# Kernel tuning notes

Hardware: AMD Instinct MI355X
Metric: run time of the kernel (lower is better)

## Reference

```python
import math
import jax
import jax.numpy as jnp
from jax import lax
import numpy as np

D_MODEL = 1024
BATCH = 4
SEQ = 4096
DEPTH = 1
DEC_BATCH = 32
DEC_SEQ = 1
PAST_LEN = 16384
PAGE_SIZE = 128

D_MIX = D_MODEL
HEAD_DIM = 64
D_NSA = D_MIX // 2
N_HEADS = D_NSA // HEAD_DIM
N_KV = N_HEADS // 4
HPG = N_HEADS // N_KV
CMP_BLOCK = 32
CMP_STRIDE = 16
CMP_HIDDEN = HEAD_DIM
SEL_BLOCK = 64
TOP_N = 16
WINDOW = 512
Q_BLOCK = 128
D_RET = D_MIX - D_NSA
N_RET_HEADS = 4
DV_RET = D_RET // N_RET_HEADS
DK_RET = DV_RET // 2
RET_CHUNK = 128
ROPE_BASE = 10000.0
EPS = 1e-6
NEG = -1e30
FORCE = 1e4
KV_W = N_KV * HEAD_DIM
COLS = (D_NSA, KV_W, KV_W, KV_W, KV_W, KV_W, KV_W, 3 * N_HEADS, D_NSA,
        N_RET_HEADS * DK_RET, N_RET_HEADS * DK_RET, D_RET, D_RET)
D_IN = sum(COLS)
SPLITS = tuple(int(v) for v in np.cumsum(COLS)[:-1])


def rmsnorm(x, g):
    xf = x.astype(jnp.float32)
    y = xf * lax.rsqrt(jnp.mean(xf * xf, axis=-1, keepdims=True) + EPS)
    return (y * g.astype(jnp.float32)).astype(x.dtype)


def masked_softmax(s, mask):
    p = jax.nn.softmax(jnp.where(mask, s, NEG), axis=-1)
    return jnp.where(mask, p, 0.0)


def rotary(x, pos):
    xf = x.astype(jnp.float32)
    half = xf.shape[-1] // 2
    freqs = ROPE_BASE ** (-jnp.arange(half, dtype=jnp.float32) / half)
    ang = pos.astype(jnp.float32)[:, None] * freqs[None, :]
    cos = jnp.cos(ang)[None, :, None, :]
    sin = jnp.sin(ang)[None, :, None, :]
    x1, x2 = xf[..., :half], xf[..., half:]
    return jnp.concatenate([x1 * cos - x2 * sin, x1 * sin + x2 * cos], axis=-1)


def pad_rows(x, mult):
    extra = (-x.shape[1]) % mult
    return jnp.pad(x, ((0, 0), (0, extra)) + ((0, 0),) * (x.ndim - 2))


def gather_pages(cache, page_table):
    rows = cache[page_table]
    return rows.reshape(page_table.shape[0], -1, *cache.shape[2:])


def compress(x, pe, w1, w2):
    b, l = x.shape[:2]
    n_chunk = l // CMP_STRIDE
    span = CMP_BLOCK // CMP_STRIDE
    n_cmp = n_chunk - span + 1
    ch = x.reshape(b, n_chunk, CMP_STRIDE, N_KV, HEAD_DIM)
    blocks = jnp.concatenate([ch[:, o:o + n_cmp] for o in range(span)], axis=2)
    h = jax.nn.silu(jnp.einsum('bnlgd,ldf->bngf', blocks + pe[:, None, :], w1))
    return jnp.einsum('bngf,fd->bngd', h, w2)


def nsa_block(q, q_pos, kc, vc, ks_blk, vs_blk, kw, vw, kw_pos, gates):
    f32 = jnp.float32
    scale = HEAD_DIM ** -0.5
    q = q.astype(f32)
    b, nq = q.shape[:2]
    n_cmp, n_sel = kc.shape[1], ks_blk.shape[1]
    t = q_pos[:, None]
    c_end = jnp.arange(n_cmp, dtype=jnp.int32) * CMP_STRIDE + CMP_BLOCK - 1
    c_mask = (c_end[None, :] <= t)[None, :, None, None, :]
    s_c = jnp.einsum('bqghd,bngd->bqghn', q, kc.astype(f32)) * scale
    p_c = masked_softmax(s_c, c_mask)
    o_c = jnp.einsum('bqghn,bngd->bqghd', p_c, vc.astype(f32))
    ratio = SEL_BLOCK // CMP_STRIDE
    span = CMP_BLOCK // CMP_STRIDE
    imp = jnp.pad(p_c.sum(axis=3), ((0, 0), (0, 0), (0, 0), (span - 1, ratio * n_sel - n_cmp)))
    imp_t = imp[..., span - 1:span - 1 + ratio * n_sel]
    for n in range(1, span):
        imp_t = imp_t + imp[..., span - 1 - n:span - 1 - n + ratio * n_sel]
    imp_s = imp_t.reshape(b, nq, N_KV, n_sel, ratio).sum(axis=-1)
    blk = jnp.arange(n_sel, dtype=jnp.int32)[None, :]
    jt = (q_pos // SEL_BLOCK)[:, None]
    s_valid = blk * SEL_BLOCK <= t
    forced = (blk == 0) | (blk == jt) | (blk == jt - 1)
    score = jnp.where(s_valid[None, :, None, :], jnp.where(forced[None, :, None, :], FORCE, imp_s), NEG)
    k_eff = min(TOP_N, n_sel)
    _, idx = lax.top_k(score, k_eff)
    b_i = jnp.arange(b)[:, None, None, None]
    g_i = jnp.arange(N_KV)[None, None, :, None]
    ks_sel = ks_blk.transpose(0, 3, 1, 2, 4)[b_i, g_i, idx]
    vs_sel = vs_blk.transpose(0, 3, 1, 2, 4)[b_i, g_i, idx]
    kpos = idx[..., None] * SEL_BLOCK + jnp.arange(SEL_BLOCK, dtype=jnp.int32)
    s_mask = (kpos <= q_pos[None, :, None, None, None]).reshape(b, nq, N_KV, 1, k_eff * SEL_BLOCK)
    s_s = jnp.einsum('bqghd,bqgksd->bqghks', q, ks_sel.astype(f32)) * scale
    s_s = s_s.reshape(b, nq, N_KV, HPG, k_eff * SEL_BLOCK)
    p_s = masked_softmax(s_s, s_mask).reshape(b, nq, N_KV, HPG, k_eff, SEL_BLOCK)
    o_s = jnp.einsum('bqghks,bqgksd->bqghd', p_s, vs_sel.astype(f32))
    kp = kw_pos[None, :]
    w_mask = ((kp <= t) & (kp > t - WINDOW) & (kp >= 0))[None, :, None, None, :]
    s_w = jnp.einsum('bqghd,bwgd->bqghw', q, kw.astype(f32)) * scale
    p_w = masked_softmax(s_w, w_mask)
    o_w = jnp.einsum('bqghw,bwgd->bqghd', p_w, vw.astype(f32))
    g = gates.astype(f32)
    return g[..., 0:1] * o_c + g[..., 1:2] * o_s + g[..., 2:3] * o_w


def retention(q, k, v, s0):
    b, l = q.shape[:2]
    cl = math.gcd(l, RET_CHUNK)
    n = l // cl
    log_g = jnp.log(1.0 - 2.0 ** (-5.0 - jnp.arange(N_RET_HEADS, dtype=jnp.float32)))
    i = jnp.arange(cl, dtype=jnp.float32)
    diff = i[:, None] - i[None, :]
    d_in = jnp.where(diff >= 0, jnp.exp(log_g[:, None, None] * jnp.maximum(diff, 0.0)), 0.0)
    xi = jnp.exp(log_g[None, :] * (i[:, None] + 1.0))
    zeta = jnp.exp(log_g[None, :] * (cl - 1.0 - i[:, None]))
    g_c = jnp.exp(log_g * cl)

    def chunks(a):
        return a.reshape(b, n, cl, *a.shape[2:]).swapaxes(0, 1)

    def step(s, inp):
        qc, kc, vc = inp
        a = jnp.einsum('bihd,bjhd->bhij', qc, kc) * d_in
        o = jnp.einsum('bhij,bjhe->bihe', a, vc) + jnp.einsum('bihd,bhde->bihe', qc, s) * xi[None, :, :, None]
        s = s * g_c[None, :, None, None] + jnp.einsum('bjhd,bjhe->bhde', kc * zeta[None, :, :, None], vc)
        return s, o

    s, o = lax.scan(step, s0, (chunks(q), chunks(k), chunks(v)))
    return o.swapaxes(0, 1).reshape(b, l, N_RET_HEADS, DV_RET), s


def mix_inputs(x, c, g_norm, w_ada, b_ada, w_in, g_q, g_ks, g_kw):
    b, l = x.shape[:2]
    shift, scale, gate = jnp.split(jax.nn.silu(c) @ w_ada + b_ada, 3, axis=-1)
    h = rmsnorm(x, g_norm) * (1.0 + scale[:, None, :]) + shift[:, None, :]
    q, kc, vc, ks, vs, kw, vw, br, g_a, rq, rk, rv, g_r = jnp.split(h @ w_in, SPLITS, axis=-1)

    def kv(a):
        return a.reshape(b, l, N_KV, HEAD_DIM)

    q = rmsnorm(q.reshape(b, l, N_HEADS, HEAD_DIM), g_q).reshape(b, l, N_KV, HPG, HEAD_DIM)
    br = jax.nn.sigmoid(br).reshape(b, l, N_KV, HPG, 3)
    return (gate, q, kv(kc), kv(vc), rmsnorm(kv(ks), g_ks), kv(vs), rmsnorm(kv(kw), g_kw), kv(vw), br, g_a,
            rq.reshape(b, l, N_RET_HEADS, DK_RET), rk.reshape(b, l, N_RET_HEADS, DK_RET),
            rv.reshape(b, l, N_RET_HEADS, DV_RET), g_r)


def mix_outputs(x, gate, o_nsa, g_a, o_ret, g_r, g_ret, w_out):
    b, l = x.shape[:2]
    y_a = o_nsa.reshape(b, l, D_NSA).astype(x.dtype) * jax.nn.silu(g_a)
    y_r = rmsnorm(o_ret, g_ret).reshape(b, l, D_RET).astype(x.dtype) * jax.nn.silu(g_r)
    return x + gate[:, None, :] * (jnp.concatenate([y_a, y_r], axis=-1) @ w_out)


def prompt_layer(x, c, W):
    (g_norm, w_ada, b_ada, w_in, g_q, g_kc, g_ks, g_kw, pe_ck, w_ck1, w_ck2,
     pe_cv, w_cv1, w_cv2, g_ret, w_out) = W
    b, l = x.shape[:2]
    pos = jnp.arange(l, dtype=jnp.int32)
    (gate, q, kc_raw, vc_raw, ks, vs, kw, vw, br, g_a, rq, rk, rv, g_r) = mix_inputs(
        x, c, g_norm, w_ada, b_ada, w_in, g_q, g_ks, g_kw)
    kc = rmsnorm(compress(kc_raw, pe_ck, w_ck1, w_ck2), g_kc)
    vc = compress(vc_raw, pe_cv, w_cv1, w_cv2)
    ks_blk = ks.reshape(b, l // SEL_BLOCK, SEL_BLOCK, N_KV, HEAD_DIM)
    vs_blk = vs.reshape(b, l // SEL_BLOCK, SEL_BLOCK, N_KV, HEAD_DIM)
    pad_w = ((0, 0), (WINDOW, 0), (0, 0), (0, 0))
    kw_pad = jnp.pad(kw, pad_w)
    vw_pad = jnp.pad(vw, pad_w)
    qb = min(Q_BLOCK, l)

    def q_block(i):
        s0 = i * qb
        return nsa_block(lax.dynamic_slice_in_dim(q, s0, qb, axis=1),
                         s0 + jnp.arange(qb, dtype=jnp.int32), kc, vc, ks_blk, vs_blk,
                         lax.dynamic_slice_in_dim(kw_pad, s0, WINDOW + qb, axis=1),
                         lax.dynamic_slice_in_dim(vw_pad, s0, WINDOW + qb, axis=1),
                         s0 - WINDOW + jnp.arange(WINDOW + qb, dtype=jnp.int32),
                         lax.dynamic_slice_in_dim(br, s0, qb, axis=1))

    o_nsa = lax.map(q_block, jnp.arange(l // qb, dtype=jnp.int32))
    o_nsa = o_nsa.swapaxes(0, 1).reshape(b, l, N_KV, HPG, HEAD_DIM)
    s_init = jnp.zeros((b, N_RET_HEADS, DK_RET, DV_RET), jnp.float32)
    o_ret, s_ret = retention(rotary(rq, pos), rotary(rk, pos) * DK_RET ** -0.5, rv.astype(jnp.float32), s_init)
    y = mix_outputs(x, gate, o_nsa, g_a, o_ret, g_r, g_ret, w_out)
    keep = min(WINDOW, l)
    return y, (jnp.stack([kc_raw, vc_raw], axis=2), jnp.stack([ks, vs], axis=2),
               jnp.stack([kw[:, l - keep:], vw[:, l - keep:]], axis=2), s_ret.astype(x.dtype))


def sample_layer(x, c, cache_cmp, cache_slc, state_win, state_ret, page_table, W):
    (g_norm, w_ada, b_ada, w_in, g_q, g_kc, g_ks, g_kw, pe_ck, w_ck1, w_ck2,
     pe_cv, w_cv1, w_cv2, g_ret, w_out) = W
    b, l = x.shape[:2]
    pos = PAST_LEN + jnp.arange(l, dtype=jnp.int32)
    (gate, q, kc_raw, vc_raw, ks, vs, kw, vw, br, g_a, rq, rk, rv, g_r) = mix_inputs(
        x, c, g_norm, w_ada, b_ada, w_in, g_q, g_ks, g_kw)
    new_cmp = jnp.stack([kc_raw, vc_raw], axis=2)
    new_slc = jnp.stack([ks, vs], axis=2)
    full_cmp = pad_rows(jnp.concatenate(
        [gather_pages(cache_cmp, page_table).astype(x.dtype), new_cmp], axis=1), CMP_STRIDE)
    kc = rmsnorm(compress(full_cmp[:, :, 0], pe_ck, w_ck1, w_ck2), g_kc)
    vc = compress(full_cmp[:, :, 1], pe_cv, w_cv1, w_cv2)
    full_slc = pad_rows(jnp.concatenate(
        [gather_pages(cache_slc, page_table).astype(x.dtype), new_slc], axis=1), SEL_BLOCK)
    slc_blk = full_slc.reshape(b, -1, SEL_BLOCK, 2, N_KV, HEAD_DIM)
    wb = state_win.shape[1]
    win = jnp.concatenate([state_win.astype(x.dtype), jnp.stack([kw, vw], axis=2)], axis=1)
    win_pos = PAST_LEN - wb + jnp.arange(wb + l, dtype=jnp.int32)
    o_nsa = nsa_block(q, pos, kc, vc, slc_blk[:, :, :, 0], slc_blk[:, :, :, 1],
                      win[:, :, 0], win[:, :, 1], win_pos, br)
    o_ret, s_ret = retention(rotary(rq, pos), rotary(rk, pos) * DK_RET ** -0.5,
                             rv.astype(jnp.float32), state_ret.astype(jnp.float32))
# ... rest of the reference not shown
```

## Files before the change

### kernel.hip

```cpp
#include <hip/hip_runtime.h>
#include <stdint.h>
#include <stdio.h>

namespace {
typedef unsigned short bf16_t;
typedef short bf16x8 __attribute__((ext_vector_type(8)));
typedef float f32x4 __attribute__((ext_vector_type(4)));

constexpr int D_MODEL = 1024, BATCH = 4, SEQ = 4096, DEC_BATCH = 32, PAST = 16384;
constexpr int NPAGES = 128, NPHYS = 5120;
constexpr int TP = BATCH * SEQ;
constexpr int R = TP + DEC_BATCH;
constexpr int RPAD = 16640;
constexpr int D_IN = 3352, NPAD = 3584;
constexpr int C_Q = 0, C_KC = 512, C_KS = 768, C_KW = 1024, C_BR = 1280, C_GA = 1304, C_RQ = 1816, C_RK = 2072, C_RV = 2328, C_GR = 2840;
constexpr float EPS = 1e-6f;
constexpr int NT = 512;
constexpr int LDS_BYTES = 147456 + 64 + 8192 + 256;

struct Params {
    const float *x_prompt, *x_sample, *c_prompt, *c_sample, *cache_cmp, *cache_slc, *state_win, *state_ret;
    const int* page_table;
    const float *g_norm, *w_ada, *b_ada, *w_in, *g_q, *g_kc, *g_ks, *g_kw, *pe_ck, *w_ck1, *w_ck2, *pe_cv, *w_cv1, *w_cv2, *g_ret, *w_out;
    float *y, *p_cmp, *p_slc, *p_win, *p_ret, *s_cmp, *s_slc, *s_win, *s_ret;
// ... 192 lines not shown
    for (int nn = 0; nn < 64; ++nn) WT[(size_t)(n0 + nn) * K + k0 + lane] = f2bf(scr[lane * 65 + nn]);
    WSYNC();
}
__device__ __forceinline__ void p0_w1p(const Params& p, int bid, int nblk) {
    const size_t gt = (size_t)bid * NT + opaque_tid(), ngt = (size_t)nblk * NT;
    for (size_t i = gt; i < (size_t)2 * 128 * 1024; i += ngt) {
        const int kv = (int)(i >> 17), n = (int)(i >> 10) & 127, kp = (int)i & 1023;
        const int ks = kp >> 5, G = (kp >> 3) & 3, j = kp & 7;
        const int k = ks * 32 + 16 * (j >> 2) + 4 * G + (j & 3);
        const int l = (k >> 6) + (n >= 64 ? 16 : 0), d = k & 63, f = n & 63;
        p.w1p[i] = f2bf((kv ? p.w_cv1 : p.w_ck1)[(size_t)(l * 64 + d) * 64 + f]);
    }
}
__device__ __forceinline__ void p0_weights(const Params& p, char* lds, int bid, int nblk) {
    const int tid = opaque_tid(), lane = tid & 63, wave = tid >> 6;
    float* scr = (float*)lds + wave * (64 * 65);
    const int gw = bid * 8 + wave, ngw = nblk * 8;
    constexpr int I_IN = 16 * 112, I_OUT = 16 * 16;
    for (int it = gw; it < I_IN + I_OUT; it += ngw) {
        if (it < I_IN) {
            const int kb = it / 112, nb = it % 112, k0 = kb * 64, n0 = nb * 32;
            const int pn = n0 >> 8, pl = n0 & 255, bj = pl >> 7, wc = (pl >> 5) & 3;
            const int cb = tile_src(pn) + wc * 64 + bj * 32;
            const int lim = pn == 13 ? 1304 : D_IN;
            float tv[32];
#pragma unroll
            for (int i = 0; i < 32; ++i) { const int kk = 2 * i + (lane >> 5), c = cb + (lane & 31); tv[i] = c < lim ? p.w_in[(size_t)(k0 + kk) * D_IN + c] : 0.f; }
#pragma unroll
            for (int i = 0; i < 32; ++i) scr[(2 * i + (lane >> 5)) * 33 + (lane & 31)] = tv[i];
            WSYNC();
            const int c8 = lane & 7;
            for (int j = 0; j < 4; ++j) {
                const int n = (lane >> 3) + 8 * j; const float* s = scr + (8 * c8) * 33 + n;
                uint4 o; o.x = cvt_pk_bf16(s[0], s[33]); o.y = cvt_pk_bf16(s[66], s[99]); o.z = cvt_pk_bf16(s[132], s[165]); o.w = cvt_pk_bf16(s[198], s[231]);
                *(uint4*)(p.bt_in + (size_t)(n0 + n) * 1024 + k0 + 8 * c8) = o;
            }
            WSYNC();
        } else transpose_item(p.w_out, 1024, 1024, p.bt_out, scr, it - I_IN, lane, 16);
    }
    const size_t gt = (size_t)bid * NT + tid, ngt = (size_t)nblk * NT;
    for (size_t i = gt; i < (size_t)4097 * 32; i += ngt) {
        const int pi = (int)(i >> 5), fi = (int)i & 31;
        const float ang = (float)(pi < 4096 ? pi : PAST) * powf(10000.f, -(float)fi / 32.f);
        float sn, cs; sincosf(ang, &sn, &cs);
        p.ropec[i] = cs; p.ropes[i] = sn;
    }
    if (bid == (nblk > 200 ? 200 : 0) && wave == 0) {
        const float gq = wave_max(fabsf(p.g_q[lane])), gc = wave_max(fabsf(p.g_kc[lane])), gs = wave_max(fabsf(p.g_ks[lane])), gw = wave_max(fabsf(p.g_kw[lane]));
        if (lane == 0) { const float k = 8.f * 1.03f * 1.44269504088896f * gq; p.attb[0] = k * gc; p.attb[1] = k * gs; p.attb[2] = k * gw; p.attb[3] = 0.f; }
    }
    for (size_t i = gt; i < (size_t)2 * 64 * 64; i += ngt) {
        const int kv = (int)(i >> 12), d = (int)(i >> 6) & 63, f = (int)i & 63;
        p.w2t[i] = f2bf((kv ? p.w_cv2 : p.w_ck2)[f * 64 + d]);
    }
    for (size_t i = gt; i < (size_t)2 * 8 * 64; i += ngt) {
        const int which = (int)(i >> 9), bg = (int)(i >> 6) & 7, d = (int)i & 63;
        (which ? p.vc : p.kc)[((size_t)bg * 256 + 255) * 64 + d] = 0;
    }
    {
        constexpr int NW = 32 * 511 * 64;
        const int gti = (int)gt, ngti = (int)ngt;
#define SW_SRC(i) (p.state_win + (size_t)((i) / (511 * 64)) * 512 * 256 + 256 + (size_t)((i) % (511 * 64)) * 4)
#define SW_DST(i) (p.s_win + (size_t)((i) / (511 * 64)) * 512 * 256 + (size_t)((i) % (511 * 64)) * 4)
#define SW_LD(j) const int ix##j = ib + j * ngti, cx##j = ix##j < NW ? ix##j : NW - 1; const float4 vx##j = *(const float4*)SW_SRC(cx##j);
#define SW_ST(j) if (ix##j < NW) *(float4*)SW_DST(ix##j) = vx##j;
        for (int ib = gti; ib < NW; ib += 8 * ngti) {
            SW_LD(0) SW_LD(1) SW_LD(2) SW_LD(3) SW_LD(4) SW_LD(5) SW_LD(6) SW_LD(7)
            SW_ST(0) SW_ST(1) SW_ST(2) SW_ST(3) SW_ST(4) SW_ST(5) SW_ST(6) SW_ST(7)
        }
#undef SW_SRC
#undef SW_DST
#undef SW_LD
#undef SW_ST
    }
}

__device__ __forceinline__ void p1_norm(const Params& p, char* lds, int bid, int nblk) {
    const int tid = opaque_tid(), lane = tid & 63, wave = tid >> 6;
    volatile int* slot = (volatile int*)(lds + 147456 + 16);
    for (;;) {
        __syncthreads();
        if (tid == 0) *slot = (int)__hip_atomic_fetch_add(p.bar + 3456 + 32, 1u, __ATOMIC_RELAXED, __HIP_MEMORY_SCOPE_AGENT);
        __syncthreads();
        const int chunk = *slot;
        if (chunk * 32 >= R) break;
        if (chunk * 32 < TP) {
            const float* shift = p.mod + (chunk >> 7) * 3072, *scale = shift + 1024;
            const int rw = chunk * 32 + wave;
            float4 v[4][4], g[4], sc[4], sh[4];
#pragma unroll
            for (int q = 0; q < 4; ++q)
#pragma unroll
                for (int j = 0; j < 4; ++j) v[q][j] = *(const float4*)(p.x_prompt + (size_t)(rw + 8 * q) * 1024 + j * 256 + lane * 4);
#pragma unroll
            for (int j = 0; j < 4; ++j) { const int c = j * 256 + lane * 4; g[j] = *(const float4*)(p.g_norm + c); sc[j] = *(const float4*)(scale + c); sh[j] = *(const float4*)(shift + c); }
#pragma unroll
            for (int q = 0; q < 4; ++q) {
                float ss = 0.f;
#pragma unroll
                for (int j = 0; j < 4; ++j) ss += v[q][j].x * v[q][j].x + v[q][j].y * v[q][j].y + v[q][j].z * v[q][j].z + v[q][j].w * v[q][j].w;
                const float rs = rsqrtf(wave_sum(ss) * (1.f / 1024.f) + EPS);
#pragma unroll
                for (int j = 0; j < 4; ++j) {
                    ushort4 o;
                    o.x = f2bf(v[q][j].x * rs * g[j].x * (1.f + sc[j].x) + sh[j].x);
                    o.y = f2bf(v[q][j].y * rs * g[j].y * (1.f + sc[j].y) + sh[j].y);
                    o.z = f2bf(v[q][j].z * rs * g[j].z * (1.f + sc[j].z) + sh[j].z);
                    o.w = f2bf(v[q][j].w * rs * g[j].w * (1.f + sc[j].w) + sh[j].w);
                    *(ushort4*)(p.H + (size_t)(rw + 8 * q) * 1024 + j * 256 + lane * 4) = o;
                }
            }
            continue;
        }
      for (int r = chunk * 32 + wave; r < R && r < chunk * 32 + 32; r += 8) {
        const float* xr = r < TP ? p.x_prompt + (size_t)r * 1024 : p.x_sample + (size_t)(r - TP) * 1024;
        const int mrow = r < TP ? (r >> 12) : 4 + (r - TP);
        const float* shift = p.mod + mrow * 3072, *scale = shift + 1024;
        float4 v[4]; float ss = 0.f;
#pragma unroll
        for (int j = 0; j < 4; ++j) { v[j] = *(const float4*)(xr + j * 256 + lane * 4); ss += v[j].x * v[j].x + v[j].y * v[j].y + v[j].z * v[j].z + v[j].w * v[j].w; }
        const float rs = rsqrtf(wave_sum(ss) * (1.f / 1024.f) + EPS);
#pragma unroll
        for (int j = 0; j < 4; ++j) {
            const int c = j * 256 + lane * 4;
            const float4 g = *(const float4*)(p.g_norm + c), sc = *(const float4*)(scale + c), sh = *(const float4*)(shift + c);
            ushort4 o;
            o.x = f2bf(v[j].x * rs * g.x * (1.f + sc.x) + sh.x);
            o.y = f2bf(v[j].y * rs * g.y * (1.f + sc.y) + sh.y);
            o.z = f2bf(v[j].z * rs * g.z * (1.f + sc.z) + sh.z);
            o.w = f2bf(v[j].w * rs * g.w * (1.f + sc.w) + sh.w);
            *(ushort4*)(p.H + (size_t)r * 1024 + c) = o;
        }
      }
    }
}

constexpr int BM = 256, BK = 64, HALF = 128, HT = HALF * BK;
__device__ __forceinline__ int lds_byte(int r, int c) {
    int st = (r >> 4) * 2 + (c >> 5), rr = r & 15, cc = c & 31, ob = rr * 64 + cc * 2;
    return st * 1024 + (ob ^ (((ob >> 9) & 1) << 5));
}
__device__ __forceinline__ void stage_rc(int b, int& Rr, int& Cc) {
    int st = b / 1024, sb = b % 1024, swz = sb ^ (((sb >> 9) & 1) << 5);
    Rr = (st >> 1) * 16 + swz / 64; Cc = (st & 1) * 32 + (swz % 64) / 2;
}

template <class Epi>
__device__ __forceinline__ void gemm_phase(const bf16_t* __restrict__ A, const bf16_t* __restrict__ Bt, int nM, int nN, int K, char* lds, int bid, int nblk, const Epi& epi) {
    bf16_t* shm = (bf16_t*)lds;
#define SA(b, h) (shm + ((b) * 2 + (h)) * HT)
#define SB(b, h) (shm + (4 + (b) * 2 + (h)) * HT)
#define STAGE_X(T, P, BASE, br, kt) do { long _g = (long)(br) * K + (long)(kt) * BK; \
    for (int _i = 0; _i < 2; ++_i) { int _b = (T) * 16 + _i * 8192; int _r, _c; stage_rc(_b, _r, _c); \
      __builtin_amdgcn_global_load_lds((const unsigned*)(BASE + _g + (long)_r * K + _c), \
        (__attribute__((address_space(3))) unsigned*)((char*)(P) + _b), 16, 0, 0); } } while (0)
#define STAGE(P, BASE, br, kt) STAGE_X(tz0, P, BASE, br, kt)
#define LDA(dst, b, h) for (int m = 0; m < 4; ++m) for (int k = 0; k < 2; ++k) \
    dst[m][k] = *reinterpret_cast<const bf16x8*>((char*)SA(b, h) + lds_byte(wr * 64 + m * 16 + fr, k * 32 + fq * 8))
#define LDB(dst, b, h) for (int n = 0; n < 2; ++n) for (int k = 0; k < 2; ++k) \
    dst[n][k] = *reinterpret_cast<const bf16x8*>((char*)SB(b, h) + lds_byte(wc * 32 + n * 16 + fr, k * 32 + fq * 8))
#define MMA(ai, bj, At, Bt_) do { __builtin_amdgcn_s_setprio(1); \
    for (int m = 0; m < 4; ++m) for (int n = 0; n < 2; ++n) for (int k = 0; k < 2; ++k) \
      acc[ai][bj][m][n] = __builtin_amdgcn_mfma_f32_16x16x32_bf16(Bt_[n][k], At[m][k], acc[ai][bj][m][n], 0, 0, 0); \
    __builtin_amdgcn_s_setprio(0); } while (0)
#define WAIT_V(n) asm volatile("s_waitcnt vmcnt(" #n ")" ::: "memory")
#define WAIT_L(n) asm volatile("s_waitcnt lgkmcnt(" #n ")" ::: "memory")
#define BAR __builtin_amdgcn_s_barrier()
#define SCHED __builtin_amdgcn_sched_barrier(0)
// ... 464 lines not shown
                const f32x4 x0 = *(const f32x4*)(a + g * 64), x1 = *(const f32x4*)(a + g * 64 + 16);
                u32x4 t; t[0] = cvt_pk_bf16(x0[0], x0[1]); t[1] = cvt_pk_bf16(x0[2], x0[3]); t[2] = cvt_pk_bf16(x1[0], x1[1]); t[3] = cvt_pk_bf16(x1[2], x1[3]);
                af[g] = __builtin_bit_cast(bf16x8, t);
            }
#pragma unroll
            for (int nt = 0; nt < 8; ++nt) {
                const bf16x8 wf = *(const bf16x8*)(wbase + (size_t)nt * 16 * 1024 + s * 32);
                acc[0][nt] = __builtin_amdgcn_mfma_f32_16x16x32_bf16(af[0], wf, acc[0][nt], 0, 0, 0);
                acc[1][nt] = __builtin_amdgcn_mfma_f32_16x16x32_bf16(af[1], wf, acc[1][nt], 0, 0, 0);
            }
        }
        __syncthreads();
#pragma unroll
        for (int g = 0; g < 2; ++g)
#pragma unroll
            for (int nt = 0; nt < 8; ++nt) part[((wave * 2 + g) * 8 + nt) * 64 + lane] = acc[g][nt];
        __syncthreads();
        if (wave < 2) {
            const int g = wave;
            f32x4 tot[8];
#pragma unroll
            for (int nt = 0; nt < 8; ++nt) {
                tot[nt] = part[((0 * 2 + g) * 8 + nt) * 64 + lane];
#pragma unroll
                for (int w = 1; w < 8; ++w) tot[nt] += part[((w * 2 + g) * 8 + nt) * 64 + lane];
            }
            f32x4 pre[4];
#pragma unroll
            for (int nt = 0; nt < 4; ++nt) {
                const float bias = p.b1[kv * 64 + nt * 16 + fr];
                const float nb0 = __shfl_down(tot[4 + nt][0], 16);
                pre[nt][0] = tot[nt][0] + tot[4 + nt][1] + bias; pre[nt][1] = tot[nt][1] + tot[4 + nt][2] + bias;
                pre[nt][2] = tot[nt][2] + tot[4 + nt][3] + bias; pre[nt][3] = tot[nt][3] + nb0 + bias;
            }
            bf16_t* hb = (bf16_t*)(lds + 131072) + wave * 1024;
            bf16_t* dst = (kv ? p.vc : p.kc) + ((size_t)(b * 2 + g) * 256 + c0) * 64;
            cmp_second_layer(p, kv, pre, hb, p.w2t + (size_t)kv * 4096, dst, lane);
        }
        __syncthreads();
    }
}
__device__ __forceinline__ void compress_seams(const Params& p, int bid, int nblk) {
    const int tid = opaque_tid(), lane = tid & 63, wave = tid >> 6;
    if (bid < 0) return;
    for (int it = bid * 8 + wave; it < 32 * 2 * 2 * 63; it += nblk * 8) {
        const int Tt = it % 63, rest = it / 63, g = rest & 1, kv = (rest >> 1) & 1, b = rest >> 2;
        const size_t sa = ((size_t)((b * 2 + kv) * 64 + Tt) * 2 + g) * 64 + lane, sb = ((size_t)((b * 2 + kv) * 64 + Tt + 1) * 2 + g) * 64 + lane;
        const float h = silu(p.seamA[sa] + p.seamB[sb] + p.b1[kv * 64 + lane]);
        const float* w2 = kv ? p.w_cv2 : p.w_ck2;
        float o = 0.f;
        for (int f = 0; f < 64; ++f) o += bf2f(f2bf(__shfl(h, f))) * bf2f(f2bf(w2[f * 64 + lane]));
        if (kv == 0) { const float rs = rsqrtf(wave_sum(o * o) * (1.f / 64.f) + EPS); o = o * rs * p.g_kc[lane]; }
        ((kv ? p.vcs : p.kcs) + ((size_t)(b * 2 + g) * 1024 + 16 * Tt + 15) * 64)[lane] = f2bf(o);
    }
}
template <typename T>
__device__ __forceinline__ void attend64(const float* qs, float* pl, const T* kbase, const T* vbase, size_t stride, bool valid, int lane, float (&m)[4], float (&l)[4], float (&o)[4]) {
    float s[4] = {0.f, 0.f, 0.f, 0.f};
    if (valid) {
        const T* kr = kbase + (size_t)lane * stride;
        float kfa[8][8];
#pragma unroll
        for (int c = 0; c < 8; ++c) load8(kr + c * 8, kfa[c]);
#pragma unroll
        for (int c = 0; c < 8; ++c)
#pragma unroll
            for (int h = 0; h < 4; ++h)
#pragma unroll
                for (int j = 0; j < 8; ++j) s[h] += qs[h * 64 + c * 8 + j] * kfa[c][j];
    }
    const unsigned long long vm = __ballot(valid);
    if (vm == 0ull) return;
#pragma unroll
    for (int h = 0; h < 4; ++h) {
        const float sv = valid ? s[h] * 0.125f : -1e30f;
        const float mn = fmaxf(m[h], wave_max(sv));
        const float alpha = __expf(m[h] - mn);
        const float pv = valid ? __expf(sv - mn) : 0.f;
        l[h] = l[h] * alpha + wave_sum(pv); o[h] *= alpha; m[h] = mn;
        pl[h * 64 + lane] = pv;
    }
    WSYNC();
    const int kfirst = __ffsll((long long)vm) - 1;
#pragma unroll 16
    for (int kk = 0; kk < 64; ++kk) {
        const int kr = ((vm >> kk) & 1ull) ? kk : kfirst;
        const float vv = load1(vbase + (size_t)kr * stride + lane);
#pragma unroll
        for (int h = 0; h < 4; ++h) o[h] += pl[h * 64 + kk] * vv;
    }
    WSYNC();
}

__device__ __forceinline__ void cmp_branch(const float* qs, float* pl, float* ps, const bf16_t* kc, const bf16_t* vc, int n_c, int lane, float (&oc)[4]) {
    float m[4] = {-1e30f, -1e30f, -1e30f, -1e30f}, l[4] = {0.f, 0.f, 0.f, 0.f};
    for (int c0 = 0; c0 < n_c; c0 += 64) {
        const bool valid = c0 + lane < n_c;
        float s[4] = {0.f, 0.f, 0.f, 0.f};
        if (valid) {
            const bf16_t* kr = kc + (size_t)(c0 + lane) * 64;
#pragma unroll 2
            for (int c = 0; c < 8; ++c) {
                float kf[8]; load8(kr + c * 8, kf);
#pragma unroll
                for (int h = 0; h < 4; ++h)
#pragma unroll
                    for (int j = 0; j < 8; ++j) s[h] += qs[h * 64 + c * 8 + j] * kf[j];
            }
        }
#pragma unroll
        for (int h = 0; h < 4; ++h) {
            const float sv = valid ? s[h] * 0.125f : -1e30f;
            const float mn = fmaxf(m[h], wave_max(sv));
            const float pv = valid ? __expf(sv - mn) : 0.f;
            l[h] = l[h] * __expf(m[h] - mn) + wave_sum(pv); m[h] = mn;
        }
    }
    for (int c0 = 0; c0 < n_c; c0 += 64) {
        const bool valid = c0 + lane < n_c;
        float s[4] = {0.f, 0.f, 0.f, 0.f};
        if (valid) {
            const bf16_t* kr = kc + (size_t)(c0 + lane) * 64;
#pragma unroll 2
            for (int c = 0; c < 8; ++c) {
                float kf[8]; load8(kr + c * 8, kf);
#pragma unroll
                for (int h = 0; h < 4; ++h)
#pragma unroll
                    for (int j = 0; j < 8; ++j) s[h] += qs[h * 64 + c * 8 + j] * kf[j];
            }
        }
        float psum = 0.f;
#pragma unroll
        for (int h = 0; h < 4; ++h) {
            const float pv = valid ? __expf(s[h] * 0.125f - m[h]) / l[h] : 0.f;
            pl[h * 64 + lane] = pv; psum += pv;
        }
        if (valid) ps[1 + c0 + lane] = psum;
        WSYNC();
        const int nk = min(64, n_c - c0);
        for (int kk = 0; kk < nk; ++kk) {
            const float vv = bf2f(vc[(size_t)(c0 + kk) * 64 + lane]);
#pragma unroll
            for (int h = 0; h < 4; ++h) oc[h] += pl[h * 64 + kk] * vv;
        }
        WSYNC();
    }
}

__device__ __forceinline__ void topk16(float* sc, int* sel, int n_sel, int lane) {
    for (int round = 0; round < 16; ++round) {
        float bv = -3.0e38f; int bi = 0x7fffffff;
        for (int j = lane; j < n_sel; j += 64) { const float v = sc[j]; if (v > bv) { bv = v; bi = j; } }
#pragma unroll
        for (int o = 1; o < 64; o <<= 1) {
            const float ov = __shfl_xor(bv, o); const int oi = __shfl_xor(bi, o);
            if (ov > bv || (ov == bv && oi < bi)) { bv = ov; bi = oi; }
        }
        if (lane == 0) { sel[round] = bi; sc[bi] = -3.4e38f; }
        WSYNC();
    }
}

constexpr int ATT_WLDS = 256 + 256 + 1040 + 272 + 16;
__device__ __forceinline__ void p5_attention(const Params& p, char* lds, int bid, int nblk) {
    const int tid = threadIdx.x, lane = tid & 63, wave = tid >> 6;
    float* wl = (float*)lds + wave * ATT_WLDS;
// ... 295 lines not shown
#pragma unroll
    for (int dt = 0; dt < 4; ++dt) {
        const int d = dt * 16 + G * 4;
        const uint2 gav = gavv[dt];
        float v[4];
#pragma unroll
        for (int rg = 0; rg < 4; ++rg) v[rg] = g0 * oc[dt][rg] + g1 * os[dt][rg] + g2 * ow[dt][rg];
        v[0] *= __uint_as_float(gav.x << 16); v[1] *= __uint_as_float(gav.x & 0xffff0000u);
        v[2] *= __uint_as_float(gav.y << 16); v[3] *= __uint_as_float(gav.y & 0xffff0000u);
        uint2 o; o.x = cvt_pk_bf16(v[0], v[1]); o.y = cvt_pk_bf16(v[2], v[3]);
        *(uint2*)(p.yar + r * 1024 + colb + d) = o;
    }
}

__device__ __forceinline__ void dot4(const float* qs, const bf16_t* kr, float (&s)[4]) {
    uint4 raw[8];
#pragma unroll
    for (int c = 0; c < 8; ++c) raw[c] = *(const uint4*)(kr + c * 8);
#pragma unroll
    for (int c = 0; c < 8; ++c) {
        float kf[8];
        kf[0] = __uint_as_float(raw[c].x << 16); kf[1] = __uint_as_float(raw[c].x & 0xffff0000u); kf[2] = __uint_as_float(raw[c].y << 16); kf[3] = __uint_as_float(raw[c].y & 0xffff0000u);
        kf[4] = __uint_as_float(raw[c].z << 16); kf[5] = __uint_as_float(raw[c].z & 0xffff0000u); kf[6] = __uint_as_float(raw[c].w << 16); kf[7] = __uint_as_float(raw[c].w & 0xffff0000u);
#pragma unroll
        for (int hh = 0; hh < 4; ++hh)
#pragma unroll
            for (int j = 0; j < 8; ++j) s[hh] += qs[hh * 64 + c * 8 + j] * kf[j];
    }
}
__device__ __forceinline__ void att_sample_unit(const Params& p, char* lds, int b, int g) {
    const int tid = opaque_tid(), lane = tid & 63, wave = tid >> 6;
    float* L = (float*)lds;
    float* qs = L;
    float* ps = L + 256;
    float* sc = L + 1296;
    int* sel = (int*)(L + 1568);
    float* red = L + 1600;
    float* part = L + 1664;
    float* pl = L + 1664 + 8 * 3 * 4 * 66 + wave * 256;
    const size_t r = TP + b;
    __syncthreads();
    if (tid < 256) qs[tid] = bf2f(p.qn[r * 512 + g * 256 + tid]);
    for (int i = tid; i < 1040; i += NT) ps[i] = 0.f;
    __syncthreads();
    const bf16_t* kc = p.kcs + (size_t)(b * 2 + g) * 1024 * 64; const bf16_t* vc = p.vcs + (size_t)(b * 2 + g) * 1024 * 64;
    const int n_c = 1023;
    float m1[4] = {-1e30f, -1e30f, -1e30f, -1e30f}, l1[4] = {0.f, 0.f, 0.f, 0.f};
    for (int cc = 0; cc < 2; ++cc) {
        const int i = wave * 128 + cc * 64 + lane; const bool valid = i < n_c;
        float s[4] = {0.f, 0.f, 0.f, 0.f};
        if (valid) dot4(qs, kc + (size_t)i * 64, s);
#pragma unroll
        for (int hh = 0; hh < 4; ++hh) {
            const float sv = valid ? s[hh] * 0.125f : -1e30f;
            const float mn = fmaxf(m1[hh], wave_max(sv));
            l1[hh] = l1[hh] * __expf(m1[hh] - mn) + wave_sum(valid ? __expf(sv - mn) : 0.f); m1[hh] = mn;
        }
    }
    if (lane == 0) {
#pragma unroll
        for (int hh = 0; hh < 4; ++hh) { red[wave * 8 + hh] = m1[hh]; red[wave * 8 + 4 + hh] = l1[hh]; }
    }
    __syncthreads();
    float M[4], Ls[4];
#pragma unroll
    for (int hh = 0; hh < 4; ++hh) {
        float mm = -1e30f;
        for (int w = 0; w < 8; ++w) mm = fmaxf(mm, red[w * 8 + hh]);
        float ll = 0.f;
        for (int w = 0; w < 8; ++w) ll += red[w * 8 + 4 + hh] * __expf(red[w * 8 + hh] - mm);
        M[hh] = mm; Ls[hh] = ll;
    }
    float oc[4] = {0.f, 0.f, 0.f, 0.f};
    for (int cc = 0; cc < 2; ++cc) {
        const int i0 = wave * 128 + cc * 64, i = i0 + lane; const bool valid = i < n_c;
        float s[4] = {0.f, 0.f, 0.f, 0.f};
        if (valid) dot4(qs, kc + (size_t)i * 64, s);
        float psum = 0.f;
#pragma unroll
        for (int hh = 0; hh < 4; ++hh) { const float pv = valid ? __expf(s[hh] * 0.125f - M[hh]) / Ls[hh] : 0.f; pl[hh * 64 + lane] = pv; psum += pv; }
        if (valid) ps[1 + i] = psum;
        WSYNC();
        const int nk = min(64, n_c - i0);
#pragma unroll 16
        for (int kk = 0; kk < 64; ++kk) {
            const float vv = bf2f(vc[(size_t)(i0 + (kk < nk ? kk : 0)) * 64 + lane]);
#pragma unroll
            for (int hh = 0; hh < 4; ++hh) oc[hh] += pl[hh * 64 + kk] * vv;
        }
        WSYNC();
    }
    __syncthreads();
    if (wave == 0) {
        const int t = PAST, jt = t >> 6;
        for (int j = lane; j < 257; j += 64) {
            float imp = 0.f;
#pragma unroll
            for (int rr = 0; rr < 4; ++rr) imp += ps[4 * j + rr + 1] + ps[4 * j + rr];
            const bool valid = j * 64 <= t, forced = (j == 0) || (j == jt) || (j == jt - 1);
            sc[j] = valid ? (forced ? 1e4f : imp) : -1e30f;
        }
        WSYNC();
        topk16(sc, sel, 257, lane);
    }
    __syncthreads();
    float msv[4] = {-1e30f, -1e30f, -1e30f, -1e30f}, lsv[4] = {0.f, 0.f, 0.f, 0.f}, osv[4] = {0.f, 0.f, 0.f, 0.f};
    for (int k = 2 * wave; k < 2 * wave + 2; ++k) {
        const int j = sel[k];
        if (j * 64 > PAST) continue;
        const bool valid = j * 64 + lane <= PAST;
        if (j == 256) attend64<float>(qs, pl, p.s_slc + (size_t)b * 256 + g * 64, p.s_slc + (size_t)b * 256 + 128 + g * 64, 256, valid, lane, msv, lsv, osv);
        else {
            const int pg = p.page_table[b * NPAGES + (j >> 1)];
            const float* base = p.cache_slc + (((size_t)pg * 128 + (j & 1) * 64) * 4 + g) * 64;
            attend64<float>(qs, pl, base, base + 128, 256, valid, lane, msv, lsv, osv);
        }
    }
    float mwv[4] = {-1e30f, -1e30f, -1e30f, -1e30f}, lwv[4] = {0.f, 0.f, 0.f, 0.f}, owv[4] = {0.f, 0.f, 0.f, 0.f};
    {
        const float* base = p.s_win + ((size_t)b * 512 + wave * 64) * 256 + g * 64;
        attend64<float>(qs, pl, base, base + 128, 256, true, lane, mwv, lwv, owv);
    }
#pragma unroll
    for (int hh = 0; hh < 4; ++hh) {
        float* pc = part + ((wave * 3 + 0) * 4 + hh) * 66; pc[lane] = oc[hh];
        float* pS = part + ((wave * 3 + 1) * 4 + hh) * 66; pS[lane] = osv[hh]; if (lane == 0) { pS[64] = msv[hh]; pS[65] = lsv[hh]; }
        float* pw = part + ((wave * 3 + 2) * 4 + hh) * 66; pw[lane] = owv[hh]; if (lane == 0) { pw[64] = mwv[hh]; pw[65] = lwv[hh]; }
    }
    __syncthreads();
    if (tid < 256) {
        const int hh = tid >> 6, d = tid & 63;
        float c = 0.f;
        for (int w = 0; w < 8; ++w) c += part[((w * 3 + 0) * 4 + hh) * 66 + d];
        float res[2];
#pragma unroll
        for (int br = 1; br < 3; ++br) {
            float mm = -1e30f;
            for (int w = 0; w < 8; ++w) mm = fmaxf(mm, part[((w * 3 + br) * 4 + hh) * 66 + 64]);
            float num = 0.f, den = 0.f;
            for (int w = 0; w < 8; ++w) { const float* q = part + ((w * 3 + br) * 4 + hh) * 66; const float e = __expf(q[64] - mm); num += q[d] * e; den += q[65] * e; }
            res[br - 1] = num / den;
        }
        const float* gt = p.gates + r * 24 + g * 12 + hh * 3;
        const int col = (g * 4 + hh) * 64 + d;
        p.yar[r * 1024 + col] = f2bf((gt[0] * c + gt[1] * res[0] + gt[2] * res[1]) * bf2f(p.ga[r * 512 + col]));
    }
    __syncthreads();
}

__device__ __forceinline__ void ret_out_item(const Params& p, char* lds, int it);
__device__ __forceinline__ void att_phase(const Params& p, char* lds, int bid, int nblk) {
    const int x = bid & 7;
    unsigned* ctr = p.bar + 3584 + 64 * x;
    volatile int* slot = (volatile int*)(lds + 147456 + 16);
    const int tid = opaque_tid();
    for (;;) {
        __syncthreads();
        if (tid == 0) *slot = (int)__hip_atomic_fetch_add(ctr, 1u, __ATOMIC_RELAXED, __HIP_MEMORY_SCOPE_AGENT);
        __syncthreads();
        const int w = *slot;
        if (w >= 136) break;
        if (w < 8) att_sample_unit(p, lds, 4 * x + (w >> 1), w & 1);
        else att_prompt_unit(p, lds, x >> 1, x & 1, 127 - (w - 8));
    }
}
__device__ __forceinline__ void ret_out_queue(const Params& p, char* lds, int bid, int nblk) {
    const int x = bid & 7;
// ... 209 lines not shown
#pragma unroll
                    for (int ks = 0; ks < 2; ++ks) {
                        const int row = jt * 16 + fr;
                        const bf16x8 kf = *(const LAS bf16x8*)(l3 + row * 128 + (((ks * 4 + G) ^ (row & 7)) * 16));
                        st[jt] = __builtin_amdgcn_mfma_f32_16x16x32_bf16(kf, qf[ks], st[jt], 0, 0, 0);
                    }
                    if (jt == wave) {
#pragma unroll
                        for (int rg = 0; rg < 4; ++rg) if (4 * G + rg > fr) st[jt][rg] = 0.f;
                    }
                }
            }
            f32x4 o[8];
#pragma unroll
            for (int et = 0; et < 8; ++et) o[et] = (f32x4){0.f, 0.f, 0.f, 0.f};
#pragma unroll
            for (int js = 0; js < 4; ++js) {
                if (2 * js <= wave) {
                    u32x4 pk;
                    pk[0] = cvt_pk_bf16(st[2 * js][0], st[2 * js][1]); pk[1] = cvt_pk_bf16(st[2 * js][2], st[2 * js][3]);
                    pk[2] = cvt_pk_bf16(st[2 * js + 1][0], st[2 * js + 1][1]); pk[3] = cvt_pk_bf16(st[2 * js + 1][2], st[2 * js + 1][3]);
                    const bf16x8 pf = __builtin_bit_cast(bf16x8, pk);
                    const int j0 = js * 32 + 4 * G;
#pragma unroll
                    for (int et = 0; et < 8; ++et) {
                        const bf16x8 vf = cat8(ret_tr(l3 + 16384, 256, j0, et * 16, fr), ret_tr(l3 + 16384, 256, j0 + 16, et * 16, fr));
                        o[et] = __builtin_amdgcn_mfma_f32_16x16x32_bf16(vf, pf, o[et], 0, 0, 0);
                    }
                }
            }
#pragma unroll
            for (int ks = 0; ks < 2; ++ks) {
                const int d0 = ks * 32 + 4 * G;
#pragma unroll
                for (int et = 0; et < 8; ++et) {
                    const bf16x8 sf = cat8(ret_tr(l3 + 49152, 256, d0, et * 16, fr), ret_tr(l3 + 49152, 256, d0 + 16, et * 16, fr));
                    o[et] = __builtin_amdgcn_mfma_f32_16x16x32_bf16(sf, qp[ks], o[et], 0, 0, 0);
                }
            }
            float ss = 0.f;
#pragma unroll
            for (int et = 0; et < 8; ++et)
#pragma unroll
                for (int rg = 0; rg < 4; ++rg) ss += o[et][rg] * o[et][rg];
            ss += __shfl_xor(ss, 16); ss += __shfl_xor(ss, 32);
            const float rs = rsqrtf(ss * (1.f / 128.f) + EPS);
            float4 grv[8]; uint2 gvv[8];
#pragma unroll
            for (int et = 0; et < 8; ++et) { const int e = et * 16 + 4 * G; grv[et] = *(const float4*)(p.g_ret + e); gvv[et] = *(const uint2*)(p.gr + ri * 512 + h * 128 + e); }
#pragma unroll
            for (int et = 0; et < 8; ++et) {
                const int e = et * 16 + 4 * G;
                const float4 gr = grv[et];
                const uint2 gv = gvv[et];
                uint2 ov;
                ov.x = cvt_pk_bf16(o[et][0] * rs * gr.x * __uint_as_float(gv.x << 16), o[et][1] * rs * gr.y * __uint_as_float(gv.x & 0xffff0000u));
                ov.y = cvt_pk_bf16(o[et][2] * rs * gr.z * __uint_as_float(gv.y << 16), o[et][3] * rs * gr.w * __uint_as_float(gv.y & 0xffff0000u));
                *(uint2*)(p.yar + ri * 1024 + 512 + h * 128 + e) = ov;
            }
        } else {
            const int bh = it - 512, h = bh & 3, b = bh >> 2;
            const size_t r = TP + b;
            float* red = (float*)lds;
            float o = 0.f;
            if (tid < 128) {
                const int e = tid;
                const bf16_t* qr = p.rq + r * 256 + h * 64; const bf16_t* kr = p.rk + r * 256 + h * 64;
                const float* S0 = p.state_ret + (size_t)bh * 8192;
                float qs = 0.f, qk = 0.f;
                for (int d = 0; d < 64; ++d) { const float q = bf2f(qr[d]); qs += q * S0[d * 128 + e]; qk += q * bf2f(kr[d]); }
                o = qs * ret_gamma(h) + qk * bf2f(p.rv[r * 512 + h * 128 + e]);
                const float s2 = wave_sum(o * o);
                if (lane == 0) red[wave] = s2;
            }
            __syncthreads();
            if (tid < 128) {
                const float rs = rsqrtf((red[0] + red[1]) * (1.f / 128.f) + EPS);
                p.yar[r * 1024 + 512 + h * 128 + tid] = f2bf(o * rs * p.g_ret[tid] * bf2f(p.gr[r * 512 + h * 128 + tid]));
            }
        }
    }
}

__device__ __forceinline__ void out_sample(const Params& p, int bid, int nblk) {
    const int tid = opaque_tid(), lane = tid & 63, wave = tid >> 6, fr = lane & 15, G = lane >> 4;
    for (int it = bid * 8 + wave; it < 128; it += nblk * 8) {
        const int mt = it >> 6, nt = it & 63;
        const bf16_t* arow = p.yar + (size_t)(TP + mt * 16 + fr) * 1024 + G * 8;
        const bf16_t* brow = p.bt_out + (size_t)(nt * 16 + fr) * 1024 + G * 8;
        f32x4 acc = {0.f, 0.f, 0.f, 0.f};
#pragma unroll 8
        for (int ks = 0; ks < 32; ++ks) {
            const bf16x8 a = *(const bf16x8*)(arow + ks * 32), b = *(const bf16x8*)(brow + ks * 32);
            acc = __builtin_amdgcn_mfma_f32_16x16x32_bf16(a, b, acc, 0, 0, 0);
        }
        const int c = nt * 16 + fr;
#pragma unroll
        for (int rg = 0; rg < 4; ++rg) {
            const int sb = mt * 16 + 4 * G + rg;
            p.y[(size_t)(TP + sb) * 1024 + c] = p.x_sample[(size_t)sb * 1024 + c] + p.mod[(4 + sb) * 3072 + 2048 + c] * acc[rg];
        }
    }
}
__global__ void __launch_bounds__(NT, 2) k_mega(Params p) {
    extern __shared__ __attribute__((aligned(16))) char lds[];
    const int bid = blockIdx.x, nblk = gridDim.x;
    uint4* xbw = (uint4*)(lds + 147456);
    if (threadIdx.x == 0) *xbw = make_uint4(0u, 0u, 0u, 0u);
    __syncthreads();
    XcdBarrier bar = xcd_barrier_post(p.bar, (volatile LAS unsigned*)xbw);
    p0_w1p(p, bid, nblk); wg_signal(p.bar + 3536, true);
    p0_adaln(p, lds, bid, nblk); __syncthreads(); p0_weights(p, lds, bid, nblk); __syncthreads();
    wg_wait(p.bar + 3536, (unsigned)nblk, p.bar + XB_TMO);
    compress_sample(p, lds, bid, nblk);
    wg_wait(p.bar + 3520, 192u, p.bar + XB_TMO);
    p1_norm(p, lds, bid, nblk);
    xcd_barrier(bar);
    { EpiIn e{&p}; gemm_phase(p.H, p.bt_in, RPAD / 256, NPAD / 256, 1024, lds, bid, nblk, e); }
    if (nblk == 256) compress_seams(p, bid - 142, 114); else compress_seams(p, bid, nblk);
    xcd_barrier(bar);
    {
        volatile int* slot = (volatile int*)(lds + 147456 + 16);
        for (;;) {
            __syncthreads();
            if (threadIdx.x == 0) *slot = (int)__hip_atomic_fetch_add(p.bar + 3456 + 48, 1u, __ATOMIC_RELAXED, __HIP_MEMORY_SCOPE_AGENT);
            __syncthreads();
            const int w = *slot;
            if (w >= 136 + 512) break;
            if (w < 136) compress_prompt_ksplit_item(p, lds, w); else ret_local_item(p, lds, w - 136);
        }
    }
    xcd_barrier(bar);
    p6b_scan(p, bid, nblk); wg_signal(p.bar + 3456, true);
    att_phase(p, lds, bid, nblk);
    ret_out_queue(p, lds, bid, nblk);
    xcd_barrier(bar);
    { EpiOut e{&p}; gemm_phase(p.yar, p.bt_out, TP / 256, 4, 1024, lds, bid, nblk, e); }
    out_sample(p, nblk - 1 - bid, nblk);
}
}

extern "C" void kernel_launch(void* const* d_in, const int* in_sizes, int n_in, void* d_out, int out_size, void* d_ws, size_t ws_size, hipStream_t stream) {
    Params p{};
    p.x_prompt = (const float*)d_in[0]; p.x_sample = (const float*)d_in[1]; p.c_prompt = (const float*)d_in[2]; p.c_sample = (const float*)d_in[3];
    p.cache_cmp = (const float*)d_in[4]; p.cache_slc = (const float*)d_in[5]; p.state_win = (const float*)d_in[6]; p.state_ret = (const float*)d_in[7];
    p.page_table = (const int*)d_in[8];
    p.g_norm = (const float*)d_in[9]; p.w_ada = (const float*)d_in[10]; p.b_ada = (const float*)d_in[11]; p.w_in = (const float*)d_in[12];
    p.g_q = (const float*)d_in[13]; p.g_kc = (const float*)d_in[14]; p.g_ks = (const float*)d_in[15]; p.g_kw = (const float*)d_in[16];
    p.pe_ck = (const float*)d_in[17]; p.w_ck1 = (const float*)d_in[18]; p.w_ck2 = (const float*)d_in[19];
    p.pe_cv = (const float*)d_in[20]; p.w_cv1 = (const float*)d_in[21]; p.w_cv2 = (const float*)d_in[22];
    p.g_ret = (const float*)d_in[23]; p.w_out = (const float*)d_in[24];
    float* o = (float*)d_out;
    p.y = o; o += (size_t)R * 1024;
    p.p_cmp = o; o += (size_t)TP * 256; p.p_slc = o; o += (size_t)TP * 256; p.p_win = o; o += (size_t)4 * 512 * 256; p.p_ret = o; o += (size_t)16 * 8192;
    p.s_cmp = o; o += 32 * 256; p.s_slc = o; o += 32 * 256; p.s_win = o; o += (size_t)32 * 512 * 256; p.s_ret = o; o += (size_t)128 * 8192;
    char* w = (char*)d_ws; size_t off = 0;
    auto take = [&](size_t bytes) { char* q = w + off; off += (bytes + 255) & ~(size_t)255; return q; };
    p.bar = (unsigned*)take(16384);
    p.mod = (float*)take(36 * 3072 * 4);
    p.bt_in = (bf16_t*)take((size_t)NPAD * 1024 * 2);
    p.bt_out = (bf16_t*)take((size_t)1024 * 1024 * 2);
    p.H = (bf16_t*)take((size_t)RPAD * 1024 * 2);
    p.praw = (float*)take((size_t)RPAD * NPAD * 4);
    p.qn = (bf16_t*)take((size_t)R * 512 * 2);
    p.kcr = (bf16_t*)take((size_t)TP * 128 * 2); p.vcr = (bf16_t*)take((size_t)TP * 128 * 2);
    p.ks = (bf16_t*)take((size_t)TP * 128 * 2); p.vs = (bf16_t*)take((size_t)TP * 128 * 2);
    p.kw = (bf16_t*)take((size_t)TP * 128 * 2); p.vw = (bf16_t*)take((size_t)TP * 128 * 2);
    p.gates = (float*)take((size_t)R * 24 * 4);
    p.ga = (bf16_t*)take((size_t)R * 512 * 2); p.gr = (bf16_t*)take((size_t)R * 512 * 2);
    p.rq = (bf16_t*)take((size_t)R * 256 * 2); p.rk = (bf16_t*)take((size_t)R * 256 * 2); p.rv = (bf16_t*)take((size_t)R * 512 * 2);
    p.kc = (bf16_t*)take((size_t)4 * 2 * 256 * 64 * 2); p.vc = (bf16_t*)take((size_t)4 * 2 * 256 * 64 * 2);
    p.kcs = (bf16_t*)take((size_t)32 * 2 * 1024 * 64 * 2); p.vcs = (bf16_t*)take((size_t)32 * 2 * 1024 * 64 * 2);
    p.yar = (bf16_t*)take((size_t)RPAD * 1024 * 2);
    p.sloc = (float*)take((size_t)512 * 8192 * 4); p.spre = (float*)take((size_t)512 * 8192 * 4);
    p.oret = (float*)take((size_t)R * 512 * 4);
    p.w1p = (bf16_t*)take((size_t)2 * 128 * 1024 * 2); p.w2t = (bf16_t*)take((size_t)2 * 64 * 64 * 2); p.b1 = (float*)take(128 * 4);
    p.attb = (float*)take(256);
    p.ropec = (float*)take((size_t)4097 * 32 * 4); p.ropes = (float*)take((size_t)4097 * 32 * 4);
    p.seamA = (float*)take((size_t)32 * 2 * 64 * 2 * 64 * 4); p.seamB = (float*)take((size_t)32 * 2 * 64 * 2 * 64 * 4);
    if (off > ws_size) { fprintf(stderr, "workspace too small: need %zu have %zu\n", off, ws_size); return; }
    static int grid = 0;
    if (grid == 0) {
        int dev = 0, cus = 0, per_cu = 0;
        if (hipGetDevice(&dev) != hipSuccess || hipDeviceGetAttribute(&cus, hipDeviceAttributeMultiprocessorCount, dev) != hipSuccess) { fprintf(stderr, "device query failed\n"); grid = -1; return; }
        if (hipFuncSetAttribute((const void*)k_mega, hipFuncAttributeMaxDynamicSharedMemorySize, LDS_BYTES) != hipSuccess) { fprintf(stderr, "hipFuncSetAttribute failed\n"); grid = -1; return; }
        if (hipOccupancyMaxActiveBlocksPerMultiprocessor(&per_cu, (const void*)k_mega, NT, LDS_BYTES) != hipSuccess || per_cu < 1) { fprintf(stderr, "occupancy query: %d blocks per CU\n", per_cu); grid = -1; return; }
        (void)hipGetLastError();
        grid = cus;
    }
    if (grid < 0) return;
    (void)hipMemsetAsync(p.bar, 0, 16384, stream);
    hipLaunchKernelGGL(k_mega, dim3(grid), dim3(NT), LDS_BYTES, stream, p);
}
```

Before: 751.1 us.

## Split sample out-projection K across waves, prioritize sample norm chunk, deepen unrolls

The sample-row output projection now gives each 16x16 tile to one workgroup, with its eight waves splitting the K dimension and reducing partial MFMA results through LDS. This shortens the serial MFMA chain per tile but adds two block barriers per tile, and the tiles are now assigned starting from block 0 rather than the last block. The norm work queue now hands the sample chunk out first, so the decode path's normalization starts early. The value-accumulation loops in the attention and compression branches are unrolled 32 instead of 16.

```diff
diff --git a/kernel.hip b/kernel.hip
--- a/kernel.hip
+++ b/kernel.hip
@@ -298,8 +298,9 @@
         __syncthreads();
         if (tid == 0) *slot = (int)__hip_atomic_fetch_add(p.bar + 3456 + 32, 1u, __ATOMIC_RELAXED, __HIP_MEMORY_SCOPE_AGENT);
         __syncthreads();
-        const int chunk = *slot;
-        if (chunk * 32 >= R) break;
+        const int pulled = *slot;
+        if (pulled * 32 >= R) break;
+        const int chunk = pulled == 0 ? TP / 32 : pulled - 1;
         if (chunk * 32 < TP) {
             const float* shift = p.mod + (chunk >> 7) * 3072, *scale = shift + 1024;
             const int rw = chunk * 32 + wave;
@@ -930,7 +931,7 @@
     }
     WSYNC();
     const int kfirst = __ffsll((long long)vm) - 1;
-#pragma unroll 16
+#pragma unroll 32
     for (int kk = 0; kk < 64; ++kk) {
         const int kr = ((vm >> kk) & 1ull) ? kk : kfirst;
         const float vv = load1(vbase + (size_t)kr * stride + lane);
@@ -1392,7 +1393,7 @@
         if (valid) ps[1 + i] = psum;
         WSYNC();
         const int nk = min(64, n_c - i0);
-#pragma unroll 16
+#pragma unroll 32
         for (int kk = 0; kk < 64; ++kk) {
             const float vv = bf2f(vc[(size_t)(i0 + (kk < nk ? kk : 0)) * 64 + lane]);
 #pragma unroll
@@ -1768,23 +1769,37 @@
     }
 }
 
-__device__ __forceinline__ void out_sample(const Params& p, int bid, int nblk) {
+__device__ __forceinline__ void out_sample(const Params& p, char* lds, int bid, int nblk) {
     const int tid = opaque_tid(), lane = tid & 63, wave = tid >> 6, fr = lane & 15, G = lane >> 4;
-    for (int it = bid * 8 + wave; it < 128; it += nblk * 8) {
+    f32x4* part = (f32x4*)lds;
+    for (int it = bid; it < 128; it += nblk) {
         const int mt = it >> 6, nt = it & 63;
-        const bf16_t* arow = p.yar + (size_t)(TP + mt * 16 + fr) * 1024 + G * 8;
-        const bf16_t* brow = p.bt_out + (size_t)(nt * 16 + fr) * 1024 + G * 8;
+        const bf16_t* arow = p.yar + (size_t)(TP + mt * 16 + fr) * 1024 + wave * 128 + G * 8;
+        const bf16_t* brow = p.bt_out + (size_t)(nt * 16 + fr) * 1024 + wave * 128 + G * 8;
+        bf16x8 a[4], b[4];
+#pragma unroll
+        for (int ks = 0; ks < 4; ++ks) { a[ks] = *(const bf16x8*)(arow + ks * 32); b[ks] = *(const bf16x8*)(brow + ks * 32); }
+        const int c = nt * 16 + fr;
+        float xv[4], gv[4];
+        if (wave == 0) {
+#pragma unroll
+            for (int rg = 0; rg < 4; ++rg) { const int sb = mt * 16 + 4 * G + rg; xv[rg] = p.x_sample[(size_t)sb * 1024 + c]; gv[rg] = p.mod[(4 + sb) * 3072 + 2048 + c]; }
+        }
         f32x4 acc = {0.f, 0.f, 0.f, 0.f};
-#pragma unroll 8
-        for (int ks = 0; ks < 32; ++ks) {
-            const bf16x8 a = *(const bf16x8*)(arow + ks * 32), b = *(const bf16x8*)(brow + ks * 32);
-            acc = __builtin_amdgcn_mfma_f32_16x16x32_bf16(a, b, acc, 0, 0, 0);
-        }
-        const int c = nt * 16 + fr;
-#pragma unroll
-        for (int rg = 0; rg < 4; ++rg) {
-            const int sb = mt * 16 + 4 * G + rg;
-            p.y[(size_t)(TP + sb) * 1024 + c] = p.x_sample[(size_t)sb * 1024 + c] + p.mod[(4 + sb) * 3072 + 2048 + c] * acc[rg];
+#pragma unroll
+        for (int ks = 0; ks < 4; ++ks) acc = __builtin_amdgcn_mfma_f32_16x16x32_bf16(a[ks], b[ks], acc, 0, 0, 0);
+        __syncthreads();
+        part[wave * 64 + lane] = acc;
+        __syncthreads();
+        if (wave == 0) {
+            f32x4 tot = part[lane];
+#pragma unroll
+            for (int w = 1; w < 8; ++w) tot += part[w * 64 + lane];
+#pragma unroll
+            for (int rg = 0; rg < 4; ++rg) {
+                const int sb = mt * 16 + 4 * G + rg;
+                p.y[(size_t)(TP + sb) * 1024 + c] = xv[rg] + gv[rg] * tot[rg];
+            }
         }
     }
 }
@@ -1822,7 +1837,7 @@
     ret_out_queue(p, lds, bid, nblk);
     xcd_barrier(bar);
     { EpiOut e{&p}; gemm_phase(p.yar, p.bt_out, TP / 256, 4, 1024, lds, bid, nblk, e); }
-    out_sample(p, nblk - 1 - bid, nblk);
+    out_sample(p, lds, bid, nblk);
 }
 }
 
```

Result: faster. 723.7 us (-3.6%).
